# Optimization experiments

Measured on AMD Instinct MI355X. Metric: run time of the kernel, lower is better.

The kernel has to match this reference:

```python
"""One layer of a bidirectional hybrid encoder trunk (Griffin-style parallel gated merge).

Inputs:  x (BATCH, SEQ, D_MODEL) float32 residual stream,
         p (DEPTH, BATCH, SEQ, PLE_DIM) float32 per-layer input embeddings,
         plus per-layer parameters (leading DEPTH axis).
Output:  (BATCH, SEQ, D_MODEL) float32.

Layer i:
  h   = RMSNorm_pre(x)
  one combined input projection of h -> columns partitioned into
        [attn q | attn k | attn v | attn SiLU gate |
         delta q | delta k | delta v | delta beta (fwd,bwd) | delta decay logits (fwd,bwd) | delta SiLU gate |
         merge gate for attn branch | merge gate for delta branch]
  branch A: GQA, per-head RMS-normalised q/k, 2-D axial rotary (row = t // GRID_W, col = t % GRID_W),
            bidirectional softmax attention swept over 128-query blocks, output * SiLU(gate) -> D_MODEL
  branch B: centred depthwise short conv + SiLU on q/k/v, L2-normalised q/k, gated delta rule run
            chunk-wise forward and backward with separate beta / decay parameters, directions summed,
            per-head RMSNorm, * SiLU(gate) -> D_MODEL
  merge  : sigmoid(g_A) * y_A + sigmoid(g_B) * y_B, then one output projection
  x = x + RMSNorm_post(mix)                                  (sandwich norm)
  x = x + RMSNorm_ple(sigmoid(x W_pg) * (p[i] W_pp))          (per-layer input embedding)
"""
import math
import jax, jax.numpy as jnp
from jax import lax

D_MODEL = 1024
BATCH = 2
SEQ = 8192
DEPTH = 1

GRID_W = 64
PLE_DIM = 256
ATT_HEADS = 8
ATT_KV_HEADS = 2
HEAD_DIM = 128
Q_BLOCK = 128
ROPE_THETA = 10000.0
DN_HEADS = 8
DN_DK = 128
DN_DV = 128
CONV_K = 5
CHUNK = 64
EPS = 1e-6

ATT_W = ATT_HEADS * HEAD_DIM
KV_W = ATT_KV_HEADS * HEAD_DIM
DN_KW = DN_HEADS * DN_DK
DN_VW = DN_HEADS * DN_DV
IN_SIZES = (ATT_W, KV_W, KV_W, ATT_W,
            DN_KW, DN_KW, DN_VW, 2 * DN_HEADS, 2 * DN_HEADS, DN_VW,
            D_MODEL, D_MODEL)
IN_W = ATT_W + 2 * KV_W + ATT_W + 2 * DN_KW + DN_VW + 4 * DN_HEADS + DN_VW + 2 * D_MODEL


def rms_norm(x, w):
    xf = x.astype(jnp.float32)
    y = xf * lax.rsqrt(jnp.mean(xf * xf, axis=-1, keepdims=True) + EPS)
    return (y * w.astype(jnp.float32)).astype(x.dtype)


def l2_norm(x):
    xf = x.astype(jnp.float32)
    return xf * lax.rsqrt(jnp.sum(xf * xf, axis=-1, keepdims=True) + EPS)


def split_cols(t):
    outs, start = [], 0
    for size in IN_SIZES:
        outs.append(t[..., start:start + size])
        start += size
    return outs


def axial_rope_angles(seq_len):
    rows = seq_len // GRID_W
    row = jnp.broadcast_to(jnp.arange(rows)[:, None], (rows, GRID_W)).reshape(seq_len)
    col = jnp.broadcast_to(jnp.arange(GRID_W)[None, :], (rows, GRID_W)).reshape(seq_len)
    n_freq = HEAD_DIM // 4
    inv_freq = ROPE_THETA ** (-jnp.arange(n_freq, dtype=jnp.float32) / n_freq)
    ang = jnp.concatenate([row.astype(jnp.float32)[:, None] * inv_freq,
                           col.astype(jnp.float32)[:, None] * inv_freq], axis=-1)
    return jnp.cos(ang), jnp.sin(ang)


def apply_rope(x, cos, sin):
    xf = x.astype(jnp.float32).reshape(*x.shape[:-1], HEAD_DIM // 2, 2)
    x0, x1 = xf[..., 0], xf[..., 1]
    out = jnp.stack([x0 * cos - x1 * sin, x0 * sin + x1 * cos], axis=-1)
    return out.reshape(x.shape).astype(x.dtype)


def gqa_attention(q, k, v):
    B, Hq, S, D = q.shape
    G = Hq // ATT_KV_HEADS
    nb = S // Q_BLOCK
    qb = q.reshape(B, ATT_KV_HEADS, G, nb, Q_BLOCK, D).transpose(3, 0, 1, 2, 4, 5)
    scale = D ** -0.5

    def block(qi):
        s = jnp.einsum('bkgqd,bksd->bkgqs', qi, k).astype(jnp.float32) * scale
        pr = jax.nn.softmax(s, axis=-1).astype(v.dtype)
        return jnp.einsum('bkgqs,bksd->bkgqd', pr, v)

    o = lax.map(block, qb)
    return o.transpose(1, 2, 3, 0, 4, 5).reshape(B, Hq, S, D)


def short_conv(x, w):
    C = x.shape[-1]
    return lax.conv_general_dilated(
        x, w[:, None, :].astype(x.dtype), window_strides=(1,),
        padding=((CONV_K // 2, CONV_K // 2),),
        dimension_numbers=('NWC', 'WIO', 'NWC'), feature_group_count=C)


def chunk_gated_delta_rule(q, k, v, g, beta):
    B, H, S, DK = q.shape
    DV = v.shape[-1]
    n = S // CHUNK
    q = q.reshape(B, H, n, CHUNK, DK)
    k = k.reshape(B, H, n, CHUNK, DK)
    v = v.reshape(B, H, n, CHUNK, DV)
    beta = beta.reshape(B, H, n, CHUNK)
    g = jnp.cumsum(g.reshape(B, H, n, CHUNK), axis=-1)
    tril = jnp.tril(jnp.ones((CHUNK, CHUNK), dtype=bool))
    eye = jnp.eye(CHUNK, dtype=jnp.float32)
    decay = jnp.exp(jnp.where(tril, g[..., :, None] - g[..., None, :], -jnp.inf))
    k_beta = k * beta[..., None]
    v_beta = v * beta[..., None]
    L = jnp.tril(jnp.einsum('bhncd,bhnjd->bhncj', k_beta, k) * decay, -1)
    T = lax.linalg.triangular_solve(eye + L, jnp.broadcast_to(eye, L.shape),
                                    left_side=True, lower=True, unit_diagonal=True)
    u = jnp.einsum('bhncj,bhnjv->bhncv', T, v_beta)
    w = jnp.einsum('bhncj,bhnjd->bhncd', T, k_beta * jnp.exp(g)[..., None])
    a_intra = jnp.einsum('bhncd,bhnjd->bhncj', q, k) * decay

    def step(state, xs):
        q_c, k_c, u_c, w_c, g_c, a_c = xs
        g_last = g_c[..., -1]
        v_new = u_c - jnp.einsum('bhcd,bhdv->bhcv', w_c, state)
        o = (jnp.einsum('bhcd,bhdv->bhcv', q_c * jnp.exp(g_c)[..., None], state)
             + jnp.einsum('bhcj,bhjv->bhcv', a_c, v_new))
        k_dec = k_c * jnp.exp(g_last[..., None] - g_c)[..., None]
        state = state * jnp.exp(g_last)[..., None, None] + jnp.einsum('bhcd,bhcv->bhdv', k_dec, v_new)
        return state, o

    front = lambda t: jnp.moveaxis(t, 2, 0)
    xs = (front(q), front(k), front(u), front(w), front(g), front(a_intra))
    state0 = jnp.zeros((B, H, DK, DV), jnp.float32)
    _, o = lax.scan(step, state0, xs)
    return jnp.moveaxis(o, 0, 2).reshape(B, H, S, DV)


def bidir_gated_deltanet(q, k, v, g, beta):
    flip = lambda t: jnp.flip(t, axis=2)
    o_f = chunk_gated_delta_rule(q, k, v, g[0], beta[0])
    o_b = flip(chunk_gated_delta_rule(flip(q), flip(k), flip(v), flip(g[1]), flip(beta[1])))
    return o_f + o_b


def setup_inputs(seed: int = 0) -> dict:
    key = jax.random.key(seed)
    ks = jax.random.split(key, 20)
    nrm = lambda k, shape, scale: jax.random.normal(k, shape, jnp.float32) * scale
    gain = lambda k, shape: 1.0 + 0.02 * jax.random.normal(k, shape, jnp.float32)
    dt = jnp.exp(jax.random.uniform(ks[8], (DEPTH, 2, DN_HEADS), jnp.float32,
                                    math.log(1e-3), math.log(1e-1)))
    return {
        'x': nrm(ks[0], (BATCH, SEQ, D_MODEL), 1.0),
        'p': nrm(ks[1], (DEPTH, BATCH, SEQ, PLE_DIM), 1.0),
        'norm_pre': gain(ks[2], (DEPTH, D_MODEL)),
        'w_in': nrm(ks[3], (DEPTH, D_MODEL, IN_W), D_MODEL ** -0.5),
        'q_norm': gain(ks[4], (DEPTH, HEAD_DIM)),
        'k_norm': gain(ks[5], (DEPTH, HEAD_DIM)),
        'conv_w': nrm(ks[6], (DEPTH, CONV_K, 2 * DN_KW + DN_VW), CONV_K ** -0.5),
        'a_log': jnp.log(jax.random.uniform(ks[7], (DEPTH, 2, DN_HEADS), jnp.float32, 1.0, 16.0)),
        'dt_bias': dt + jnp.log(-jnp.expm1(-dt)),
        'dn_norm': gain(ks[9], (DEPTH, DN_DV)),
        'w_br_att': nrm(ks[10], (DEPTH, ATT_W, D_MODEL), ATT_W ** -0.5),
        'w_br_dn': nrm(ks[11], (DEPTH, DN_VW, D_MODEL), DN_VW ** -0.5),
        'w_out': nrm(ks[12], (DEPTH, D_MODEL, D_MODEL), D_MODEL ** -0.5),
        'norm_post': gain(ks[13], (DEPTH, D_MODEL)),
        'w_ple_proj': nrm(ks[14], (DEPTH, PLE_DIM, D_MODEL), PLE_DIM ** -0.5),
        'w_ple_gate': nrm(ks[15], (DEPTH, D_MODEL, D_MODEL), D_MODEL ** -0.5),
        'ple_norm': gain(ks[16], (DEPTH, D_MODEL)),
    }


def reference(x, p, norm_pre, w_in, q_norm, k_norm, conv_w, a_log, dt_bias, dn_norm,
              w_br_att, w_br_dn, w_out, norm_post, w_ple_proj, w_ple_gate, ple_norm):
    B, S, _ = x.shape
    cos, sin = axial_rope_angles(S)
    heads = lambda t, nh, hd: t.reshape(B, S, nh, hd).transpose(0, 2, 1, 3)
    for i in range(DEPTH):
        h = rms_norm(x, norm_pre[i])
        (aq, ak, av, az, dq, dk, dv, db, da, dz, gate_att, gate_dn) = split_cols(h @ w_in[i])

        q = apply_rope(rms_norm(heads(aq, ATT_HEADS, HEAD_DIM), q_norm[i]), cos, sin)
        k = apply_rope(rms_norm(heads(ak, ATT_KV_HEADS, HEAD_DIM), k_norm[i]), cos, sin)
        v = heads(av, ATT_KV_HEADS, HEAD_DIM)
        o_att = gqa_attention(q, k, v).transpose(0, 2, 1, 3).reshape(B, S, ATT_W)
        y_att = (o_att * jax.nn.silu(az)) @ w_br_att[i]

        qkv = jax.nn.silu(short_conv(jnp.concatenate([dq, dk, dv], axis=-1), conv_w[i]))
        cq, ck, cv = qkv[..., :DN_KW], qkv[..., DN_KW:2 * DN_KW], qkv[..., 2 * DN_KW:]
        qd = l2_norm(heads(cq, DN_HEADS, DN_DK)) * (DN_DK ** -0.5)
        kd = l2_norm(heads(ck, DN_HEADS, DN_DK))
        vd = heads(cv, DN_HEADS, DN_DV).astype(jnp.float32)
        da4 = da.astype(jnp.float32).reshape(B, S, 2, DN_HEADS)
        db4 = db.astype(jnp.float32).reshape(B, S, 2, DN_HEADS)
        g = -jnp.exp(a_log[i].astype(jnp.float32)) * jax.nn.softplus(da4 + dt_bias[i].astype(jnp.float32))
        beta = jax.nn.sigmoid(db4)
        g = g.transpose(2, 0, 3, 1)
        beta = beta.transpose(2, 0, 3, 1)
        o_dn = bidir_gated_deltanet(qd, kd, vd, g, beta).astype(x.dtype)
        o_dn = rms_norm(o_dn.transpose(0, 2, 1, 3), dn_norm[i]).reshape(B, S, DN_VW)
        y_dn = (o_dn * jax.nn.silu(dz)) @ w_br_dn[i]

        mix = (jax.nn.sigmoid(gate_att) * y_att + jax.nn.sigmoid(gate_dn) * y_dn) @ w_out[i]
        x = x + rms_norm(mix, norm_post[i])

        e = p[i] @ w_ple_proj[i]
        x = x + rms_norm(jax.nn.sigmoid(x @ w_ple_gate[i]) * e, ple_norm[i])
    return x
```

## Files before the change

### kernel.hip

```cpp
#include <hip/hip_runtime.h>
#include <hip/hip_cooperative_groups.h>
#include <cstdio>
#include <cstdint>
namespace cg = cooperative_groups;

using bf16 = unsigned short;
using bf16x8 = __attribute__((ext_vector_type(8))) short;
using s16x4  = __attribute__((ext_vector_type(4))) short;
using f32x16 = __attribute__((ext_vector_type(16))) float;
using f32x4  = __attribute__((ext_vector_type(4))) float;
using u32x4  = __attribute__((ext_vector_type(4))) unsigned;
using u32x2  = __attribute__((ext_vector_type(2))) unsigned;
typedef __bf16 bf16x2_t __attribute__((ext_vector_type(2)));
typedef float f32x2_t __attribute__((ext_vector_type(2)));
#define DI __device__ __forceinline__
#define MFMA(a, b, c) __builtin_amdgcn_mfma_f32_32x32x16_bf16((a), (b), (c), 0, 0, 0)

constexpr int M = 16384, SEQ = 8192, DM = 1024, INW = 8736, PLE = 256;
constexpr int C_AQ = 0, C_AK = 1024, C_AV = 1280, C_AZ = 1536, C_DQ = 2560, C_DB = 5632, C_DZ = 5664, C_GA = 6688, C_GD = 7712;
constexpr float EPS = 1e-6f;
constexpr size_t MiB = 1u << 20;
constexpr size_t WS_WT_IN = 0, WS_WT_BRA = 18 * MiB, WS_WT_BRD = 20 * MiB, WS_WT_OUT = 22 * MiB, WS_WT_PG = 24 * MiB, WS_WT_PP = 26 * MiB;
constexpr size_t WS_BAR = 29 * MiB + 131072;
constexpr size_t WS_ML = 31 * MiB;
constexpr size_t WS_HALO = 248 * MiB;
constexpr size_t WS_GB = 27 * MiB, WS_MISC = 29 * MiB, WS_GC = 30 * MiB;
constexpr size_t WS_H = 32 * MiB, WS_QA = 64 * MiB, WS_KA = 96 * MiB, WS_VA = 104 * MiB, WS_RAW = 112 * MiB, WS_TM = 208 * MiB, WS_PB = 240 * MiB;
constexpr size_t WS_MIXIN = 112 * MiB, WS_MIXO = 144 * MiB, WS_X1B = 208 * MiB, WS_END = 256 * MiB;
constexpr int LDS_BYTES = 141312 + 64;

struct Params {
  const float *x, *p, *norm_pre, *w_in, *q_norm, *k_norm, *conv_w, *a_log, *dt_bias, *dn_norm, *w_br_att, *w_br_dn, *w_out, *norm_post, *w_ple_proj, *w_ple_gate, *ple_norm;
  float* out; char* ws; int ph_lo, ph_hi;
};

DI float bf2f(unsigned short v) { return __uint_as_float(((unsigned)v) << 16); }
DI unsigned short f2bf(float f) { unsigned u = __float_as_uint(f); u += 0x7fffu + ((u >> 16) & 1u); return (unsigned short)(u >> 16); }
DI unsigned pk2(float lo, float hi) { f32x2_t v = {lo, hi}; bf16x2_t b = __builtin_convertvector(v, bf16x2_t); return __builtin_bit_cast(unsigned, b); }
DI int crow(int r, int hi) { return (r & 3) + 8 * (r >> 2) + 4 * hi; }
#define CRC(r) (((r) & 3) + 8 * ((r) >> 2))
DI float wave_sum(float v) { for (int o = 32; o > 0; o >>= 1) v += __shfl_xor(v, o); return v; }
DI float half_sum(float v) { for (int o = 16; o > 0; o >>= 1) v += __shfl_xor(v, o); return v; }
DI float sigmoidf_(float x) { return __builtin_amdgcn_rcpf(1.f + __expf(-x)); }
DI float siluf_(float x) { return x * __builtin_amdgcn_rcpf(1.f + __expf(-x)); }

DI int remap_in(int n) {
  if (n < 1536) return n; if (n < 2560) return n - 1536 + 4864; if (n < 5664) return n - 2560 + 1536; if (n < 6688) return n - 5664 + 5888; return n - 6688 + 6912;
}
template <bool REMAP> DI void transpose_w(const float* __restrict__ W, int K, int N, bf16* __restrict__ WT, float* sl) {
  const int tid = threadIdx.x;
  const int ktiles = K / 64, ntiles = (N + 63) / 64;
  for (int tile = blockIdx.x; tile < ktiles * ntiles; tile += gridDim.x) {
    const int kt = tile % ktiles, nt = tile / ktiles;
#pragma unroll
    for (int i = 0; i < 8; ++i) {
      const int kl = (tid >> 6) + i * 8, nl = tid & 63, n = nt * 64 + nl;
      sl[kl * 65 + nl] = (n < N) ? W[(size_t)(kt * 64 + kl) * N + n] : 0.f;
    }
    __syncthreads();
    const int nl = tid >> 3, kc = (tid & 7) * 8, n = nt * 64 + nl;
    if (n < N) {
      u32x4 w;
      w[0] = pk2(sl[(kc + 0) * 65 + nl], sl[(kc + 1) * 65 + nl]); w[1] = pk2(sl[(kc + 2) * 65 + nl], sl[(kc + 3) * 65 + nl]);
      w[2] = pk2(sl[(kc + 4) * 65 + nl], sl[(kc + 5) * 65 + nl]); w[3] = pk2(sl[(kc + 6) * 65 + nl], sl[(kc + 7) * 65 + nl]);
      *(u32x4*)(WT + (size_t)(REMAP ? remap_in(n) : n) * K + kt * 64 + kc) = w;
    }
    __syncthreads();
  }
}

DI void phase0(const Params& P, char* lds) {
  const int tid = threadIdx.x, wave = tid >> 6, lane = tid & 63;
  char* ws = P.ws;
  { float2* cs = (float2*)(ws + WS_MISC);
    for (int idx = blockIdx.x * 512 + tid; idx < 4096; idx += gridDim.x * 512) {
      const int pos = idx >> 5, fi = idx & 31;
      const float inv = exp2f(-(float)fi * (13.287712379549449f / 32.f));
      const float ang = (float)pos * inv;
      cs[idx] = make_float2(cosf(ang), sinf(ang));
    } }
  transpose_w<true>(P.w_in, 1024, INW, (bf16*)(ws + WS_WT_IN), (float*)lds);
  transpose_w<false>(P.w_br_att, 1024, 1024, (bf16*)(ws + WS_WT_BRA), (float*)lds);
  transpose_w<false>(P.w_br_dn, 1024, 1024, (bf16*)(ws + WS_WT_BRD), (float*)lds);
  transpose_w<false>(P.w_out, 1024, 1024, (bf16*)(ws + WS_WT_OUT), (float*)lds);
  transpose_w<false>(P.w_ple_gate, 1024, 1024, (bf16*)(ws + WS_WT_PG), (float*)lds);
  transpose_w<false>(P.w_ple_proj, 256, 1024, (bf16*)(ws + WS_WT_PP), (float*)lds);
  bf16* H = (bf16*)(ws + WS_H);
  for (int row = blockIdx.x * 8 + wave; row < M; row += gridDim.x * 8) {
    const float* xr = P.x + (size_t)row * DM;
    f32x4 v[4]; float ss = 0.f;
#pragma unroll
    for (int i = 0; i < 4; ++i) { v[i] = *(const f32x4*)(xr + i * 256 + lane * 4); ss += v[i][0] * v[i][0] + v[i][1] * v[i][1] + v[i][2] * v[i][2] + v[i][3] * v[i][3]; }
    ss = wave_sum(ss);
    const float rstd = rsqrtf(ss * (1.f / DM) + EPS);
#pragma unroll
    for (int i = 0; i < 4; ++i) {
      const f32x4 w = *(const f32x4*)(P.norm_pre + i * 256 + lane * 4);
      u32x2 o = {pk2(v[i][0] * rstd * w[0], v[i][1] * rstd * w[1]), pk2(v[i][2] * rstd * w[2], v[i][3] * rstd * w[3])};
      *(u32x2*)(H + (size_t)row * DM + i * 256 + lane * 4) = o;
    }
  }
}

DI void phase_pconv(const Params& P) {
  const int tid = threadIdx.x; char* ws = P.ws;
  bf16* PB = (bf16*)(ws + WS_PB);
  for (size_t i = (size_t)blockIdx.x * 512 + tid; i < (size_t)M * PLE / 8; i += (size_t)gridDim.x * 512) {
    const f32x4 a = *(const f32x4*)(P.p + i * 8), b = *(const f32x4*)(P.p + i * 8 + 4);
    u32x4 o = {pk2(a[0], a[1]), pk2(a[2], a[3]), pk2(b[0], b[1]), pk2(b[2], b[3])};
    *(u32x4*)(PB + i * 8) = o;
  }
}

namespace pg8 {
#define PG8_LAS __attribute__((address_space(3)))
typedef unsigned short bf16_t;
typedef short bf16x8 __attribute__((ext_vector_type(8)));
typedef float f32x4 __attribute__((ext_vector_type(4)));
typedef unsigned u32x4 __attribute__((ext_vector_type(4)));
constexpr int BM = 256, BK = 64, HALF = 128, HTB = HALF * BK * 2  , STAGE_BYTES = 8 * HTB, NXCD = 8, WGM = 8;

__host__ __device__ __forceinline__ int lds_byte(int r, int c) { const int st = (r >> 4) * 2 + (c >> 5), rr = r & 15, cc = c & 31, ob = rr * 64 + cc * 2; return st * 1024 + (ob ^ (((ob >> 9) & 1) << 5)); }
__host__ __device__ __forceinline__ void stage_rc(int b, int& R, int& C) { const int st = b / 1024, sb = b % 1024, swz = sb ^ (((sb >> 9) & 1) << 5); R = (st >> 1) * 16 + swz / 64; C = (st & 1) * 32 + (swz % 64) / 2; }
__host__ __device__ __forceinline__ int perm32(int rho) { const int n = rho >> 4, i = rho & 15; return 8 * (i >> 2) + 4 * n + (i & 3); }

struct Unit { int pm, pn, kind; };
struct Gemm { const bf16_t* A; const bf16_t* Bt; int M, N, K; };

struct StaticOrder {
    int nM, nN, nwg, G, c;
    __host__ __device__ void init(int M, int N, int G_, int c_) { nM = M / BM; nN = N / BM; nwg = nM * nN; G = G_; c = c_; }
    __host__ __device__ bool next(int i, Unit& u) const {
        const long L = (long)i * G + c; if (L >= nwg) return false;
        int wgid = (int)L; { const int q = nwg / NXCD, r = nwg % NXCD, xcd = wgid % NXCD, off = wgid / NXCD; wgid = (xcd < r ? xcd * (q + 1) : r * (q + 1) + (xcd - r) * q) + off; }
        const int nig = WGM * nN, gid = wgid / nig, fm = gid * WGM, gsz = (nM - fm) < WGM ? (nM - fm) : WGM;
        u.pm = fm + ((wgid % nig) % gsz); u.pn = (wgid % nig) / gsz; u.kind = 0; return true;
    }
    __device__ __forceinline__ void ab(const Gemm& g, const Unit& u, size_t tstep, const char*& A, const char*& B) const { A = (const char*)g.A + (size_t)u.pm * tstep; B = (const char*)g.Bt + (size_t)u.pn * tstep; }
    __device__ __forceinline__ void a_ready(const Unit&) const {}
    __device__ __forceinline__ void done(const Unit&) const {}
};
template <class Epi, class Sched, bool ALIGN_EPI = false, bool SP2 = false>
__device__ __forceinline__ void gemm_phase(PG8_LAS unsigned char* lds, const Gemm g, const Sched& S, const Epi& E) {
    const int tid = threadIdx.x, wid = __builtin_amdgcn_readfirstlane(tid >> 6), lane = tid & 63, wr = wid >> 2, wc = wid & 3, fr = lane & 15, fq = lane >> 4;
    const int K = g.K, nt = K / BK;
    unsigned voffA[2], voffB[2];
#pragma unroll
    for (int i = 0; i < 2; ++i) { int R, C; stage_rc(tid * 16 + i * 8192, R, C); const int Rb = Epi::PERM ? ((R & ~31) + perm32(R & 31)) : R;
        voffA[i] = (unsigned)(R * K + C) * 2u; voffB[i] = (unsigned)(Rb * K + C) * 2u; }
    const size_t kstep = (size_t)(BK * 2);
    const size_t hstep = (size_t)HALF * K * 2;
    const size_t tstep = 2 * hstep;
    const unsigned ldsw = (unsigned)wid * 1024u;
    const int aoff = lds_byte(wr * 64 + fr, fq * 8), boff = lds_byte(wc * 32 + fr, fq * 8);
#define PG8_SA(b, h) (((b) * 2 + (h)) * HTB)
#define PG8_SB(b, h) ((4 + (b) * 2 + (h)) * HTB)
#define PG8_STAGE(bufoff, gbase, voff) do { _Pragma("unroll") for (int _i = 0; _i < 2; ++_i) \
        __builtin_amdgcn_global_load_lds((const unsigned*)((const char*)(gbase) + (voff)[_i]), (PG8_LAS unsigned*)(lds + (bufoff) + ldsw + _i * 8192), 16, 0, 0); } while (0)
#define PG8_LDA(dst, b, h) do { _Pragma("unroll") for (int m = 0; m < 4; ++m) _Pragma("unroll") for (int k = 0; k < 2; ++k) dst[m][k] = *(const PG8_LAS bf16x8*)(lds + PG8_SA(b, h) + aoff + m * 2048 + k * 1024); } while (0)
#define PG8_LDB(dst, b, h) do { _Pragma("unroll") for (int n = 0; n < 2; ++n) _Pragma("unroll") for (int k = 0; k < 2; ++k) dst[n][k] = *(const PG8_LAS bf16x8*)(lds + PG8_SB(b, h) + boff + n * 2048 + k * 1024); } while (0)
#define PG8_MMA(ai, bj, At, Bt) do { __builtin_amdgcn_s_setprio(1); _Pragma("unroll") for (int m = 0; m < 4; ++m) _Pragma("unroll") for (int n = 0; n < 2; ++n) _Pragma("unroll") for (int k = 0; k < 2; ++k) \
        acc[ai][bj][m][n] = __builtin_amdgcn_mfma_f32_16x16x32_bf16(Bt[n][k], At[m][k], acc[ai][bj][m][n], 0, 0, 0); __builtin_amdgcn_s_setprio(0); } while (0)
#define PG8_WAIT_V(n) asm volatile("s_waitcnt vmcnt(" #n ")" ::: "memory")
#define PG8_WAIT_L(n) asm volatile("s_waitcnt lgkmcnt(" #n ")" ::: "memory")
#define PG8_BAR __builtin_amdgcn_s_barrier()
#define PG8_SCHED __builtin_amdgcn_sched_barrier(0)
    Unit cur, nxt; int ui = 0;
    if (!S.next(0, cur)) return;
    f32x4 acc[2][2][4][2];
#pragma unroll
    for (int a = 0; a < 2; ++a)
#pragma unroll
        for (int b = 0; b < 2; ++b)
#pragma unroll
            for (int m = 0; m < 4; ++m)
#pragma unroll
                for (int n = 0; n < 2; ++n) acc[a][b][m][n] = (f32x4){0.f, 0.f, 0.f, 0.f};
    bf16x8 At[4][2], B0[2][2], B1[2][2];
    const char* cA; const char* cB; S.ab(g, cur, tstep, cA, cB);
    S.a_ready(cur);
    if constexpr (SP2) {
        PG8_STAGE(PG8_SB(0, 0), cB, voffB); PG8_STAGE(PG8_SB(0, 1), cB + hstep, voffB); PG8_STAGE(PG8_SA(0, 0), cA, voffA); PG8_STAGE(PG8_SA(0, 1), cA + hstep, voffA);
        if (wr == 1) PG8_BAR;
        PG8_WAIT_V(2); PG8_BAR;
        PG8_STAGE(PG8_SB(1, 0), cB + kstep, voffB); PG8_STAGE(PG8_SA(1, 0), cA + kstep, voffA); PG8_STAGE(PG8_SB(1, 1), cB + hstep + kstep, voffB);
        PG8_WAIT_V(6); PG8_BAR;
    } else {
        PG8_STAGE(PG8_SB(0, 0), cB, voffB); PG8_STAGE(PG8_SA(0, 0), cA, voffA); PG8_STAGE(PG8_SB(0, 1), cB + hstep, voffB); PG8_STAGE(PG8_SA(0, 1), cA + hstep, voffA);
        if (wr == 1) PG8_BAR;
        PG8_WAIT_V(4); PG8_BAR;
        PG8_STAGE(PG8_SB(1, 0), cB + kstep, voffB); PG8_STAGE(PG8_SA(1, 0), cA + kstep, voffA); PG8_STAGE(PG8_SB(1, 1), cB + hstep + kstep, voffB);
// ... 604 lines not shown
        KQ_STEP(SB_QH, o0, o1, 2, 0, sp20); KQ_STEP(SB_QH, o0, o1, 2, 1, sp21); KQ_STEP(SB_QH, o0, o1, 3, 0, sp30); KQ_STEP(SB_QH, o0, o1, 3, 1, sp31);
#pragma unroll
        for (int r = 0; r < 16; ++r) { o0[r] *= sE14[CRC(r)]; o1[r] *= sE14[32 + CRC(r)]; }
      }
      __syncthreads();
#define A_STEP(MB, SS, VP) do { o0 = MFMA(ldfragP(lds + SC_AQ, 136, r32, 32 * MB + 16 * SS, hi), VP, o0); \
                                o1 = MFMA(ldfragP(lds + SC_AQ, 136, 32 + r32, 32 * MB + 16 * SS, hi), VP, o1); } while (0)
      A_STEP(0, 0, vp00); A_STEP(0, 1, vp01); A_STEP(1, 0, vp10); A_STEP(1, 1, vp11);
      { const int pb = n * 64 + 4 * hi, tb = dir ? (SEQ - 1 - pb) : pb;
        bf16* odb = OD + (size_t)tb * DM + 32 * wave + r32;
        const long sgn = dir ? -(long)DM : (long)DM;
#pragma unroll
        for (int r = 0; r < 16; ++r) { odb[sgn * CRC(r)] = (bf16)pk2(o0[r], 0.f); odb[sgn * (32 + CRC(r))] = (bf16)pk2(o1[r], 0.f); } }
      const float eg = ((const float*)(bb + SB_E1))[63];
#pragma unroll
      for (int r = 0; r < 16; ++r) { S0[r] *= eg; S1[r] *= eg; S2[r] *= eg; S3[r] *= eg; }
      { const lds_cptr kt = (lds_cptr)(bb + SB_KH) + (4 * hi + (i16 >> 2)) * 264 + (16 * g16 + 4 * (i16 & 3)) * 2;
#define S_STEP(SX, DB) do { SX = MFMA(ldfragT(kt + (DB) * 64), vd00, SX); SX = MFMA(ldfragT(kt + (DB) * 64 + 16 * 264), vd01, SX); \
                            SX = MFMA(ldfragT(kt + (DB) * 64 + 32 * 264), vd10, SX); SX = MFMA(ldfragT(kt + (DB) * 64 + 48 * 264), vd11, SX); } while (0)
        S_STEP(S0, 0); S_STEP(S1, 1); S_STEP(S2, 2); S_STEP(S3, 3); }
    }
#undef KQ_STEP
#undef T_STEP
#undef A_STEP
#undef S_STEP
  }
  __syncthreads();
}

namespace att {
constexpr int D = 128, NW = 8, QBLK = 32, KVBLK = 64;
constexpr float SCALE = 0.088388347648318440f;
constexpr float THR = 8.f;
constexpr int LDQ = 1024, LDK = 256, LDO = 1024;
constexpr size_t SHM_V = KVBLK * D * 2, SHM_K = KVBLK * D * 2, SHM_ATTN = 2 * SHM_V + 2 * SHM_K + NW * 64 * 4;
using f32x8 = __attribute__((ext_vector_type(8))) float;
#define KSWZ(row, colB) ((row) * 256 + ((colB) ^ (((row) & 7) << 4)))
#define SBAR() __builtin_amdgcn_sched_barrier(0)
DI unsigned cvtpk(float lo, float hi) { unsigned r; asm volatile("v_cvt_pk_bf16_f32 %0, %1, %2" : "=v"(r) : "v"(lo), "v"(hi)); return r; }
DI bf16x8 ld8(const bf16* p) { return *reinterpret_cast<const bf16x8*>(p); }

DI void partialSM(f32x16& p0, f32x16& p1, float mnC) {
  constexpr float C = SCALE * 1.4426950408889634f;
  asm volatile("" : "+v"(p0), "+v"(p1));
  for (int r = 0; r < 16; ++r) p0[r] = fmaf(p0[r], C, mnC); for (int r = 0; r < 16; ++r) p1[r] = fmaf(p1[r], C, mnC);
  for (int r = 0; r < 16; ++r) p0[r] = __builtin_amdgcn_exp2f(p0[r]);
}
DI void finishSM(f32x16& p0, f32x16& p1, float& l_reg, bf16x8& pa0, bf16x8& pa1, bf16x8& pa2, bf16x8& pa3) {
  for (int r = 0; r < 16; ++r) p1[r] = __builtin_amdgcn_exp2f(p1[r]);
  float ps = 0; for (int r = 0; r < 16; ++r) ps += p0[r]; for (int r = 0; r < 16; ++r) ps += p1[r];
  l_reg += ps;
#define PK4(P, BASE, OUT) do { unsigned a0 = cvtpk(P[BASE + 0], P[BASE + 1]), a1 = cvtpk(P[BASE + 2], P[BASE + 3]);   \
    unsigned b0 = cvtpk(P[BASE + 4], P[BASE + 5]), b1 = cvtpk(P[BASE + 6], P[BASE + 7]);                              \
    auto r0 = __builtin_amdgcn_permlane32_swap(a0, b0, false, false); auto r1 = __builtin_amdgcn_permlane32_swap(a1, b1, false, false); \
    u32x4 w = {r0[0], r1[0], r0[1], r1[1]}; OUT = *reinterpret_cast<bf16x8*>(&w); } while (0)
  PK4(p0, 0, pa0); PK4(p0, 8, pa1); PK4(p1, 0, pa2); PK4(p1, 8, pa3);
#undef PK4
}
DI void qkt(f32x16& p0, f32x16& p1, const bf16* Ks, const bf16x8* qr, int r32, int hi) {
  p0 = f32x16{}; p1 = f32x16{};
  for (int d0 = 0; d0 < 8; ++d0) { int cb = (d0 * 16 + hi * 8) * 2;
    bf16x8 b0 = *reinterpret_cast<const bf16x8*>((const char*)Ks + KSWZ(r32, cb));
    bf16x8 b1 = *reinterpret_cast<const bf16x8*>((const char*)Ks + KSWZ(32 + r32, cb));
    p0 = __builtin_amdgcn_mfma_f32_32x32x16_bf16(b0, qr[d0], p0, 0, 0, 0);
    p1 = __builtin_amdgcn_mfma_f32_32x32x16_bf16(b1, qr[d0], p1, 0, 0, 0); }
}
DI int v_st(int k, int c) { const int kk = (k & ~0xC) | ((k & 4) << 1) | ((k & 8) >> 1); return ((kk >> 3) * 4 + (c >> 5)) * 512 + ((kk & 7) * 32 + (c & 31)) * 2; }
DI int v_rd_base(int lane) { return ((lane & 3) << 3) | (((lane >> 2) & 3) << 6) | (((lane >> 4) & 1) << 5) | (((lane >> 5) & 1) << 8); }
constexpr int v_rd_off(int d0, int ks, int half) { return d0 * 512 + ks * 4096 + half * 2048; }
template <int OFF> DI s16x4 tr_read(int vb) {
  s16x4 r; asm volatile("ds_read_b64_tr_b16 %0, %1 offset:%2" : "=&v"(r) : "v"(vb), "i"(OFF) : "memory"); return r;
}
template <int D0> DI void pv_one(f32x16& od, int vb, bf16x8 pa0, bf16x8 pa1, bf16x8 pa2, bf16x8 pa3) {
  const s16x4 l0 = tr_read<v_rd_off(D0, 0, 0)>(vb), h0 = tr_read<v_rd_off(D0, 0, 1)>(vb), l1 = tr_read<v_rd_off(D0, 1, 0)>(vb), h1 = tr_read<v_rd_off(D0, 1, 1)>(vb);
  const s16x4 l2 = tr_read<v_rd_off(D0, 2, 0)>(vb), h2 = tr_read<v_rd_off(D0, 2, 1)>(vb), l3 = tr_read<v_rd_off(D0, 3, 0)>(vb), h3 = tr_read<v_rd_off(D0, 3, 1)>(vb);
  asm volatile("s_waitcnt lgkmcnt(0)" ::: "memory"); SBAR();
#define PK(L, H) (bf16x8){L[0], L[1], L[2], L[3], H[0], H[1], H[2], H[3]}
  od = __builtin_amdgcn_mfma_f32_32x32x16_bf16(pa0, PK(l0, h0), od, 0, 0, 0);
  od = __builtin_amdgcn_mfma_f32_32x32x16_bf16(pa1, PK(l1, h1), od, 0, 0, 0);
  od = __builtin_amdgcn_mfma_f32_32x32x16_bf16(pa2, PK(l2, h2), od, 0, 0, 0);
  od = __builtin_amdgcn_mfma_f32_32x32x16_bf16(pa3, PK(l3, h3), od, 0, 0, 0);
#undef PK
}
template <int D0> DI void pv_sm_one(f32x16& od, int vb, bf16x8 pa0, bf16x8 pa1, bf16x8 pa2, bf16x8 pa3, f32x16& p0, f32x16& p1, float mnC) {
  constexpr float C = SCALE * 1.4426950408889634f;
  const s16x4 l0 = tr_read<v_rd_off(D0, 0, 0)>(vb), h0 = tr_read<v_rd_off(D0, 0, 1)>(vb), l1 = tr_read<v_rd_off(D0, 1, 0)>(vb), h1 = tr_read<v_rd_off(D0, 1, 1)>(vb);
  const s16x4 l2 = tr_read<v_rd_off(D0, 2, 0)>(vb), h2 = tr_read<v_rd_off(D0, 2, 1)>(vb), l3 = tr_read<v_rd_off(D0, 3, 0)>(vb), h3 = tr_read<v_rd_off(D0, 3, 1)>(vb);
  asm volatile("s_waitcnt lgkmcnt(0)" ::: "memory"); SBAR();
#define PK(L, H) (bf16x8){L[0], L[1], L[2], L[3], H[0], H[1], H[2], H[3]}
  od = __builtin_amdgcn_mfma_f32_32x32x16_bf16(pa0, PK(l0, h0), od, 0, 0, 0);
  od = __builtin_amdgcn_mfma_f32_32x32x16_bf16(pa1, PK(l1, h1), od, 0, 0, 0);
#pragma unroll
  for (int r = 4 * D0; r < 4 * D0 + 4; ++r) { p0[r] = __builtin_amdgcn_exp2f(fmaf(p0[r], C, mnC)); p1[r] = fmaf(p1[r], C, mnC); }
  od = __builtin_amdgcn_mfma_f32_32x32x16_bf16(pa2, PK(l2, h2), od, 0, 0, 0);
  od = __builtin_amdgcn_mfma_f32_32x32x16_bf16(pa3, PK(l3, h3), od, 0, 0, 0);
#undef PK
}
DI void pv_sm(f32x16* o, int vb, bf16x8 pa0, bf16x8 pa1, bf16x8 pa2, bf16x8 pa3, f32x16& p0, f32x16& p1, float mnC) {
  pv_sm_one<0>(o[0], vb, pa0, pa1, pa2, pa3, p0, p1, mnC); pv_sm_one<1>(o[1], vb, pa0, pa1, pa2, pa3, p0, p1, mnC);
  pv_sm_one<2>(o[2], vb, pa0, pa1, pa2, pa3, p0, p1, mnC); pv_sm_one<3>(o[3], vb, pa0, pa1, pa2, pa3, p0, p1, mnC);
}
DI void pv_d0(f32x16* o, int vb, bf16x8 pa0, bf16x8 pa1, bf16x8 pa2, bf16x8 pa3) {
  pv_one<0>(o[0], vb, pa0, pa1, pa2, pa3); pv_one<1>(o[1], vb, pa0, pa1, pa2, pa3); pv_one<2>(o[2], vb, pa0, pa1, pa2, pa3); pv_one<3>(o[3], vb, pa0, pa1, pa2, pa3);
}

DI void attn_dense_body(const bf16* Qb, const bf16* __restrict__ Kh, const bf16* __restrict__ Vh, bf16* Ob, int ldo, float* ml, int seq, char* lds, float mnC) {
  constexpr int SDEPTH = 1;
  const int tid = threadIdx.x, wid = tid >> 6, lane = tid & 63, r32 = lane & 31, hi = lane >> 5;
  bf16* V_lds = (bf16*)lds; bf16* K_lds = (bf16*)(lds + 2 * SHM_V);
  float* ws = (float*)(lds + 2 * SHM_V + 2 * SHM_K) + wid * 64; float* li_l = ws; float* al_l = ws + 32;
  float l_reg = 0; f32x16 o[4] = {}; bf16x8 qr[8];
  const bf16* Qw = Qb + (long)(wid * QBLK + r32) * LDQ + hi * 8;
#pragma unroll
  for (int d0 = 0; d0 < 8; ++d0) qr[d0] = ld8(Qw + d0 * 16);
  const int sr = tid >> 4, sc = (tid & 15) * 8, vst0 = v_st(sr, sc), vst1 = v_st(32 + sr, sc);
  const int vb0 = (int)(uintptr_t)V_lds + v_rd_base(lane);
  struct { bf16x8 ks0, ks1; } sr_[SDEPTH];
#define SLOAD(i, k0) do { sr_[i].vs0 = ld8(&Vh[(long)((k0) + sr) * LDK + sc]); sr_[i].vs1 = ld8(&Vh[(long)((k0) + 32 + sr) * LDK + sc]); \
    sr_[i].ks0 = ld8(&Kh[(long)((k0) + sr) * LDK + sc]); sr_[i].ks1 = ld8(&Kh[(long)((k0) + 32 + sr) * LDK + sc]); } while (0)
#define SWRITE(b, i) do { *(bf16x8*)((char*)V_lds + (b) * SHM_V + vst0) = sr_[i].vs0;          \
    *(bf16x8*)((char*)V_lds + (b) * SHM_V + vst1) = sr_[i].vs1; int kc = sc * 2;               \
    *(bf16x8*)((char*)K_lds + (b) * SHM_K + KSWZ(sr, kc)) = sr_[i].ks0;                       \
    *(bf16x8*)((char*)K_lds + (b) * SHM_K + KSWZ(32 + sr, kc)) = sr_[i].ks1; } while (0)
#define SWAIT() do { asm volatile("s_waitcnt vmcnt(0)" ::: "memory"); } while (0)
  f32x16 pA0, pA1, pB0, pB1; bf16x8 pa0, pa1, pa2, pa3; const int NT = seq / KVBLK;
#define LOADK(k0) do { sr_[0].ks0 = ld8(&Kh[(long)((k0) + sr) * LDK + sc]); sr_[0].ks1 = ld8(&Kh[(long)((k0) + 32 + sr) * LDK + sc]); } while (0)
#define LOADV(k0) do { sr_[0].ks0 = ld8(&Vh[(long)((k0) + sr) * LDK + sc]); sr_[0].ks1 = ld8(&Vh[(long)((k0) + 32 + sr) * LDK + sc]); } while (0)
#define WRITEK(b) do { const int kc = sc * 2; *(bf16x8*)((char*)K_lds + (b) * SHM_K + KSWZ(sr, kc)) = sr_[0].ks0; *(bf16x8*)((char*)K_lds + (b) * SHM_K + KSWZ(32 + sr, kc)) = sr_[0].ks1; } while (0)
#define WRITEV(b) do { *(bf16x8*)((char*)V_lds + (b) * SHM_V + vst0) = sr_[0].ks0; *(bf16x8*)((char*)V_lds + (b) * SHM_V + vst1) = sr_[0].ks1; } while (0)
  {
    const bf16x8 a0 = ld8(&Kh[(long)sr * LDK + sc]), a1 = ld8(&Kh[(long)(32 + sr) * LDK + sc]);
    const bf16x8 b0 = ld8(&Vh[(long)sr * LDK + sc]), b1 = ld8(&Vh[(long)(32 + sr) * LDK + sc]);
    const bf16x8 c0 = ld8(&Kh[(long)(KVBLK + sr) * LDK + sc]), c1 = ld8(&Kh[(long)(KVBLK + 32 + sr) * LDK + sc]);
    LOADV(KVBLK);
    const int kc = sc * 2;
    *(bf16x8*)((char*)K_lds + KSWZ(sr, kc)) = a0; *(bf16x8*)((char*)K_lds + KSWZ(32 + sr, kc)) = a1;
    *(bf16x8*)((char*)V_lds + vst0) = b0; *(bf16x8*)((char*)V_lds + vst1) = b1;
    *(bf16x8*)((char*)K_lds + SHM_K + KSWZ(sr, kc)) = c0; *(bf16x8*)((char*)K_lds + SHM_K + KSWZ(32 + sr, kc)) = c1;
    __syncthreads(); }
  qkt(pA0, pA1, K_lds, qr, r32, hi); partialSM(pA0, pA1, mnC);
  for (int j = 1; j + 1 < NT; j += 2) {
    SBAR(); qkt(pB0, pB1, (bf16*)((char*)K_lds + SHM_K), qr, r32, hi);
    SWAIT(); WRITEV(1); LOADK((j + 1) * KVBLK);
    finishSM(pA0, pA1, l_reg, pa0, pa1, pa2, pa3); SBAR();
    pv_sm(o, vb0, pa0, pa1, pa2, pa3, pB0, pB1, mnC);
    SWAIT(); WRITEK(0); LOADV((j + 1) * KVBLK); __syncthreads();
    SBAR(); qkt(pA0, pA1, K_lds, qr, r32, hi);
    SWAIT(); WRITEV(0); LOADK((j + 2) * KVBLK);
    finishSM(pB0, pB1, l_reg, pa0, pa1, pa2, pa3); SBAR();
    pv_sm(o, vb0 + (int)SHM_V, pa0, pa1, pa2, pa3, pA0, pA1, mnC);
    SWAIT(); WRITEK(1); LOADV((j + 2) * KVBLK); __syncthreads();
  }
  SBAR(); qkt(pB0, pB1, (bf16*)((char*)K_lds + SHM_K), qr, r32, hi);
  finishSM(pA0, pA1, l_reg, pa0, pa1, pa2, pa3); SBAR();
  pv_sm(o, vb0, pa0, pa1, pa2, pa3, pB0, pB1, mnC);
  SWAIT(); WRITEV(1); __syncthreads();
  finishSM(pB0, pB1, l_reg, pa0, pa1, pa2, pa3); SBAR();
  pv_d0(o, vb0 + (int)SHM_V, pa0, pa1, pa2, pa3);
#undef LOADK
#undef LOADV
#undef WRITEK
#undef WRITEV
  { auto rr = __builtin_amdgcn_permlane32_swap(__float_as_uint(l_reg), __float_as_uint(l_reg), false, false); l_reg = __uint_as_float(rr[0]) + __uint_as_float(rr[1]); }
  if (hi == 0) { li_l[r32] = l_reg; if (ml) { ml[(wid * QBLK + r32) * 2] = 0.f; ml[(wid * QBLK + r32) * 2 + 1] = l_reg; } }
  asm volatile("s_waitcnt lgkmcnt(0)" ::: "memory");
  float rli[16];
#pragma unroll
  for (int r = 0; r < 16; ++r) rli[r] = __builtin_amdgcn_rcpf(li_l[crow(r, hi)]);
  bf16* Ow = Ob + (long)(wid * QBLK) * ldo;
#pragma unroll
  for (int r = 0; r < 16; ++r) { int orow = crow(r, hi);
    for (int d0 = 0; d0 < 4; ++d0) Ow[(long)orow * ldo + d0 * 32 + r32] = f2bf(o[d0][r] * rli[r]); }
#undef SLOAD
#undef SWRITE
#undef SWAIT
#undef RESC
}
}

DI void phase_mix(const Params& P, char* lds) {
  char* ws = P.ws;
#ifndef NO_DELTA
  for (int chain = blockIdx.x; chain < 32; chain += gridDim.x) delta_chain(P, lds, chain);
#endif
  unsigned* counter = (unsigned*)(ws + WS_MISC + 65536);
  volatile int* su = (volatile int*)(lds + LDS_BYTES - 16);
  bf16* QA = (bf16*)(ws + WS_QA); const bf16* KA = (const bf16*)(ws + WS_KA); const bf16* VA = (const bf16*)(ws + WS_VA);
  float gq, gk;
  { const int ln = threadIdx.x & 63;
    gq = fmaxf(fabsf(P.q_norm[ln]), fabsf(P.q_norm[ln + 64])); gk = fmaxf(fabsf(P.k_norm[ln]), fabsf(P.k_norm[ln + 64]));
    for (int o = 32; o > 0; o >>= 1) { gq = fmaxf(gq, __shfl_xor(gq, o)); gk = fmaxf(gk, __shfl_xor(gk, o)); } }
  const float mnC = -(gq * gk * 11.313708499f * 1.02f + 0.1f) * 1.4426950408889634f;
  if (threadIdx.x == 0) *su = (int)atomicAdd(counter, 1u);
  __syncthreads();
  for (;;) {
    const int it = *su;
    if (it >= 704) break;
    int nxt = -1;
    if (threadIdx.x == 0 && it < 448) nxt = (int)atomicAdd(counter, 1u);
    const int u = it < 448 ? it : 448 + ((it - 448) >> 2), qtr = (it - 448) & 3;
    const int qb = u & 31, hq = (u >> 5) & 7, b = u >> 8, kvh = hq >> 2;
    bf16* q0 = QA + ((size_t)b * SEQ + qb * 256) * 1024 + hq * 128;
    const bf16* k0 = KA + (size_t)b * SEQ * 256 + kvh * 128;
    const bf16* v0 = VA + (size_t)b * SEQ * 256 + kvh * 128;
    if (it < 448) att::attn_dense_body(q0, k0, v0, q0, 1024, nullptr, SEQ, lds, mnC);
    else {
      const int pc = it - 448;
      att::attn_dense_body(q0, k0 + (size_t)qtr * 2048 * 256, v0 + (size_t)qtr * 2048 * 256, (bf16*)(ws + WS_PB) + (size_t)pc * 256 * 128, 128, (float*)(ws + WS_ML) + (size_t)pc * 512, 2048, lds, mnC);
    }
    __syncthreads();
    if (threadIdx.x == 0) *su = nxt >= 0 ? nxt : (int)atomicAdd(counter, 1u);
    __syncthreads();
  }
}

DI void phase_rownorm(const float* __restrict__ base, const bf16* __restrict__ src, const float* __restrict__ w, float* dst, bf16* dstb) {
  const int tid = threadIdx.x, wave = tid >> 6, lane = tid & 63;
  for (int row = blockIdx.x * 8 + wave; row < M; row += gridDim.x * 8) {
    const size_t ro = (size_t)row * DM;
    f32x4 v[4]; float ss = 0.f;
#pragma unroll
    for (int i = 0; i < 4; ++i) { const u32x2 sv = *(const u32x2*)(src + ro + i * 256 + lane * 4);
      v[i] = f32x4{__uint_as_float(sv[0] << 16), __uint_as_float(sv[0] & 0xffff0000u), __uint_as_float(sv[1] << 16), __uint_as_float(sv[1] & 0xffff0000u)};
      ss += v[i][0] * v[i][0] + v[i][1] * v[i][1] + v[i][2] * v[i][2] + v[i][3] * v[i][3]; }
    ss = wave_sum(ss);
    const float rstd = rsqrtf(ss * (1.f / DM) + EPS);
#pragma unroll
    for (int i = 0; i < 4; ++i) {
      const f32x4 ww = *(const f32x4*)(w + i * 256 + lane * 4);
      const f32x4 bb = *(const f32x4*)(base + ro + i * 256 + lane * 4);
      f32x4 o;
#pragma unroll
      for (int e = 0; e < 4; ++e) o[e] = bb[e] + v[i][e] * rstd * ww[e];
      *(f32x4*)(dst + ro + i * 256 + lane * 4) = o;
      if (dstb) { u32x2 ob = {pk2(o[0], o[1]), pk2(o[2], o[3])}; *(u32x2*)(dstb + ro + i * 256 + lane * 4) = ob; }
    }
  }
}
// ... 133 lines not shown
```

Measured before the change: 1.326 ms.

## Use nontemporal loads for one-shot inputs and unfuse softmax exp from PV

Two unrelated changes. First, the weight-transpose, pre-norm and PLE-conversion phases read their fp32 inputs (weights, x, p) with nontemporal loads, since each is read once and should not pollute the cache. Second, the attention loop drops the variant that interleaved the next tile's exp2 softmax work between PV MFMAs. It now runs a plain PV pass followed by a separate partialSM call, giving up MFMA/VALU overlap for simpler scheduling and possibly lower register pressure.

```diff
diff --git a/kernel.hip b/kernel.hip
--- a/kernel.hip
+++ b/kernel.hip
@@ -55,7 +55,7 @@
 #pragma unroll
     for (int i = 0; i < 8; ++i) {
       const int kl = (tid >> 6) + i * 8, nl = tid & 63, n = nt * 64 + nl;
-      sl[kl * 65 + nl] = (n < N) ? W[(size_t)(kt * 64 + kl) * N + n] : 0.f;
+      sl[kl * 65 + nl] = (n < N) ? __builtin_nontemporal_load(W + (size_t)(kt * 64 + kl) * N + n) : 0.f;
     }
     __syncthreads();
     const int nl = tid >> 3, kc = (tid & 7) * 8, n = nt * 64 + nl;
@@ -90,7 +90,7 @@
     const float* xr = P.x + (size_t)row * DM;
     f32x4 v[4]; float ss = 0.f;
 #pragma unroll
-    for (int i = 0; i < 4; ++i) { v[i] = *(const f32x4*)(xr + i * 256 + lane * 4); ss += v[i][0] * v[i][0] + v[i][1] * v[i][1] + v[i][2] * v[i][2] + v[i][3] * v[i][3]; }
+    for (int i = 0; i < 4; ++i) { v[i] = __builtin_nontemporal_load((const f32x4*)(xr + i * 256 + lane * 4)); ss += v[i][0] * v[i][0] + v[i][1] * v[i][1] + v[i][2] * v[i][2] + v[i][3] * v[i][3]; }
     ss = wave_sum(ss);
     const float rstd = rsqrtf(ss * (1.f / DM) + EPS);
 #pragma unroll
@@ -106,7 +106,7 @@
   const int tid = threadIdx.x; char* ws = P.ws;
   bf16* PB = (bf16*)(ws + WS_PB);
   for (size_t i = (size_t)blockIdx.x * 512 + tid; i < (size_t)M * PLE / 8; i += (size_t)gridDim.x * 512) {
-    const f32x4 a = *(const f32x4*)(P.p + i * 8), b = *(const f32x4*)(P.p + i * 8 + 4);
+    const f32x4 a = __builtin_nontemporal_load((const f32x4*)(P.p + i * 8)), b = __builtin_nontemporal_load((const f32x4*)(P.p + i * 8 + 4));
     u32x4 o = {pk2(a[0], a[1]), pk2(a[2], a[3]), pk2(b[0], b[1]), pk2(b[2], b[3])};
     *(u32x4*)(PB + i * 8) = o;
   }
@@ -877,24 +877,6 @@
   od = __builtin_amdgcn_mfma_f32_32x32x16_bf16(pa3, PK(l3, h3), od, 0, 0, 0);
 #undef PK
 }
-template <int D0> DI void pv_sm_one(f32x16& od, int vb, bf16x8 pa0, bf16x8 pa1, bf16x8 pa2, bf16x8 pa3, f32x16& p0, f32x16& p1, float mnC) {
-  constexpr float C = SCALE * 1.4426950408889634f;
-  const s16x4 l0 = tr_read<v_rd_off(D0, 0, 0)>(vb), h0 = tr_read<v_rd_off(D0, 0, 1)>(vb), l1 = tr_read<v_rd_off(D0, 1, 0)>(vb), h1 = tr_read<v_rd_off(D0, 1, 1)>(vb);
-  const s16x4 l2 = tr_read<v_rd_off(D0, 2, 0)>(vb), h2 = tr_read<v_rd_off(D0, 2, 1)>(vb), l3 = tr_read<v_rd_off(D0, 3, 0)>(vb), h3 = tr_read<v_rd_off(D0, 3, 1)>(vb);
-  asm volatile("s_waitcnt lgkmcnt(0)" ::: "memory"); SBAR();
-#define PK(L, H) (bf16x8){L[0], L[1], L[2], L[3], H[0], H[1], H[2], H[3]}
-  od = __builtin_amdgcn_mfma_f32_32x32x16_bf16(pa0, PK(l0, h0), od, 0, 0, 0);
-  od = __builtin_amdgcn_mfma_f32_32x32x16_bf16(pa1, PK(l1, h1), od, 0, 0, 0);
-#pragma unroll
-  for (int r = 4 * D0; r < 4 * D0 + 4; ++r) { p0[r] = __builtin_amdgcn_exp2f(fmaf(p0[r], C, mnC)); p1[r] = fmaf(p1[r], C, mnC); }
-  od = __builtin_amdgcn_mfma_f32_32x32x16_bf16(pa2, PK(l2, h2), od, 0, 0, 0);
-  od = __builtin_amdgcn_mfma_f32_32x32x16_bf16(pa3, PK(l3, h3), od, 0, 0, 0);
-#undef PK
-}
-DI void pv_sm(f32x16* o, int vb, bf16x8 pa0, bf16x8 pa1, bf16x8 pa2, bf16x8 pa3, f32x16& p0, f32x16& p1, float mnC) {
-  pv_sm_one<0>(o[0], vb, pa0, pa1, pa2, pa3, p0, p1, mnC); pv_sm_one<1>(o[1], vb, pa0, pa1, pa2, pa3, p0, p1, mnC);
-  pv_sm_one<2>(o[2], vb, pa0, pa1, pa2, pa3, p0, p1, mnC); pv_sm_one<3>(o[3], vb, pa0, pa1, pa2, pa3, p0, p1, mnC);
-}
 DI void pv_d0(f32x16* o, int vb, bf16x8 pa0, bf16x8 pa1, bf16x8 pa2, bf16x8 pa3) {
   pv_one<0>(o[0], vb, pa0, pa1, pa2, pa3); pv_one<1>(o[1], vb, pa0, pa1, pa2, pa3); pv_one<2>(o[2], vb, pa0, pa1, pa2, pa3); pv_one<3>(o[3], vb, pa0, pa1, pa2, pa3);
 }
@@ -938,17 +920,17 @@
     SBAR(); qkt(pB0, pB1, (bf16*)((char*)K_lds + SHM_K), qr, r32, hi);
     SWAIT(); WRITEV(1); LOADK((j + 1) * KVBLK);
     finishSM(pA0, pA1, l_reg, pa0, pa1, pa2, pa3); SBAR();
-    pv_sm(o, vb0, pa0, pa1, pa2, pa3, pB0, pB1, mnC);
+    pv_d0(o, vb0, pa0, pa1, pa2, pa3); partialSM(pB0, pB1, mnC);
     SWAIT(); WRITEK(0); LOADV((j + 1) * KVBLK); __syncthreads();
     SBAR(); qkt(pA0, pA1, K_lds, qr, r32, hi);
     SWAIT(); WRITEV(0); LOADK((j + 2) * KVBLK);
     finishSM(pB0, pB1, l_reg, pa0, pa1, pa2, pa3); SBAR();
-    pv_sm(o, vb0 + (int)SHM_V, pa0, pa1, pa2, pa3, pA0, pA1, mnC);
+    pv_d0(o, vb0 + (int)SHM_V, pa0, pa1, pa2, pa3); partialSM(pA0, pA1, mnC);
     SWAIT(); WRITEK(1); LOADV((j + 2) * KVBLK); __syncthreads();
   }
   SBAR(); qkt(pB0, pB1, (bf16*)((char*)K_lds + SHM_K), qr, r32, hi);
   finishSM(pA0, pA1, l_reg, pa0, pa1, pa2, pa3); SBAR();
-  pv_sm(o, vb0, pa0, pa1, pa2, pa3, pB0, pB1, mnC);
+  pv_d0(o, vb0, pa0, pa1, pa2, pa3); partialSM(pB0, pB1, mnC);
   SWAIT(); WRITEV(1); __syncthreads();
   finishSM(pB0, pB1, l_reg, pa0, pa1, pa2, pa3); SBAR();
   pv_d0(o, vb0 + (int)SHM_V, pa0, pa1, pa2, pa3);
```

Result: no change. 1.307 ms (-1.4%).
